# Kernel tuning notes

Measured on AMD Instinct MI355X. Metric: run time of the kernel, lower is better.

The kernel has to match this reference:

```python
import math
import jax, jax.numpy as jnp
from jax import lax

D_MODEL = 1024
BATCH = 16
SEQ = 4096
DEPTH = 1
DEC_BATCH = 32
DEC_SEQ = 32
PAST_LEN = 1024

CHUNK = 64
QBLOCK = 128
EPS = 1e-6
NEG_INF = -1e30

A_HEADS = 8
A_HEAD_DIM = 64
A_WIDTH = A_HEADS * A_HEAD_DIM
DECAY_LORA = 64
AAA_LORA = 64
GATE_LORA = 160
A_COLS = 3 * A_WIDTH + DECAY_LORA + AAA_LORA + GATE_LORA
GN_EPS = 64e-5
SPLIT_A = (A_WIDTH, 2 * A_WIDTH, 3 * A_WIDTH, 3 * A_WIDTH + DECAY_LORA,
           3 * A_WIDTH + DECAY_LORA + AAA_LORA)

B_HEADS = 4
B_HEAD_DIM = 64
B_VDIM = 2 * B_HEAD_DIM
B_QK_WIDTH = B_HEADS * 2 * B_HEAD_DIM
B_V_WIDTH = B_HEADS * B_VDIM
B_COLS = 2 * B_QK_WIDTH + B_V_WIDTH

GATE_COLS = 2 * D_MODEL
N_IN = A_COLS + B_COLS + GATE_COLS
SPLIT_IN = (A_COLS, A_COLS + B_QK_WIDTH, A_COLS + 2 * B_QK_WIDTH, A_COLS + B_COLS)

D_FF = ((8 * D_MODEL + 3 * 256 - 1) // (3 * 256)) * 256


def _rmsnorm(x, g):
    xf = x.astype(jnp.float32)
    xf = xf * lax.rsqrt(jnp.mean(xf * xf, axis=-1, keepdims=True) + EPS)
    return (xf * g.astype(jnp.float32)).astype(x.dtype)


def _head_layernorm(y, w, b):
    mu = jnp.mean(y, axis=-1, keepdims=True)
    var = jnp.mean(jnp.square(y - mu), axis=-1, keepdims=True)
    yn = ((y - mu) * lax.rsqrt(var + GN_EPS)).reshape(y.shape[0], y.shape[1], -1)
    return yn * w.astype(jnp.float32) + b.astype(jnp.float32)


def _wkv_scan(r, decay, k, v, kk, b, s0):
    xs = tuple(jnp.moveaxis(z.astype(jnp.float32), 1, 0) for z in (r, decay, k, v, kk, b))

    def step(s, inp):
        r_t, d_t, k_t, v_t, kk_t, b_t = inp
        sa = jnp.einsum('bhvk,bhk->bhv', s, -kk_t)
        s = (s * d_t[:, :, None, :] + sa[..., None] * b_t[:, :, None, :]
             + v_t[..., None] * k_t[:, :, None, :])
        return s, jnp.einsum('bhvk,bhk->bhv', s, r_t)

    s_fin, ys = lax.scan(step, s0.astype(jnp.float32), xs)
    return jnp.moveaxis(ys, 0, 1), s_fin


def _rwkv7(c, shift_prev, s0, mu, w0, w2, a0, a2, g2, k_k, k_a, r_k, ln_w, ln_b):
    bsz, t = c.shape[0], c.shape[1]
    prev = jnp.concatenate([shift_prev.astype(c.dtype), c[:, :-1]], axis=1)
    xs = c + (prev - c) * mu
    r, k, v, wd, ad, gd = jnp.split(xs, SPLIT_A, axis=-1)
    w = -jax.nn.softplus(-(w0 + jnp.tanh(wd) @ w2)) - 0.5
    decay = jnp.exp(-jnp.exp(w.astype(jnp.float32)))
    a = jax.nn.sigmoid(a0 + ad @ a2)
    g = jax.nn.sigmoid(gd) @ g2
    hs = lambda z: z.reshape(bsz, t, A_HEADS, A_HEAD_DIM)
    kk = hs((k * k_k).astype(jnp.float32))
    kk = kk * lax.rsqrt(jnp.maximum(jnp.sum(kk * kk, axis=-1, keepdims=True), 1e-24))
    k = k * (1.0 + (a - 1.0) * k_a)
    r4, k4, v4, a4 = hs(r), hs(k), hs(v), hs(a)
    y, s_fin = _wkv_scan(r4, hs(decay), k4, v4, kk, kk * a4, s0)
    bonus = jnp.sum(r4 * k4 * r_k, axis=-1, keepdims=True) * v4
    y = _head_layernorm(y, ln_w, ln_b) + bonus.reshape(bsz, t, A_WIDTH).astype(jnp.float32)
    return (y * g.astype(jnp.float32)).astype(c.dtype), s_fin.astype(s0.dtype), c[:, -1:]


def _diff_core(q, k, v, lam, mask):
    s = jnp.einsum('bqhnd,bkhnd->bnhqk', q, k).astype(jnp.float32) * (B_HEAD_DIM ** -0.5)
    if mask is not None:
        s = jnp.where(mask, s, NEG_INF)
    p = jax.nn.softmax(s, axis=-1)
    attn = p[:, 0] - lam * p[:, 1]
    return jnp.einsum('bhqk,bkhe->bqhe', attn.astype(v.dtype), v)


def _diff_attn_chunk_causal(q, k, v, lam):
    bsz, t = q.shape[0], q.shape[1]
    nb = t // QBLOCK
    qb = jnp.moveaxis(q.reshape(bsz, nb, QBLOCK, B_HEADS, 2, B_HEAD_DIM), 1, 0)
    key_chunk = jnp.arange(t) // CHUNK

    def one_block(args):
        q_blk, blk = args
        q_chunk = (blk * QBLOCK + jnp.arange(QBLOCK)) // CHUNK
        mask = key_chunk[None, :] <= q_chunk[:, None]
        return _diff_core(q_blk, k, v, lam, mask)

    out = lax.map(one_block, (qb, jnp.arange(nb)))
    return jnp.moveaxis(out, 0, 1).reshape(bsz, t, B_HEADS, B_VDIM)


def _layer(x, shift_prev, s0, k_past, v_past, p, lam_init):
    bsz, t = x.shape[0], x.shape[1]
    h = _rmsnorm(x, p['norm_mix_pre'])
    c = h @ p['w_in']
    c_a, q, k, v, g_in = jnp.split(c, SPLIT_IN, axis=-1)
    y_a, s_new, shift_new = _rwkv7(c_a, shift_prev, s0, p['rwkv_mu'], p['rwkv_w0'], p['rwkv_w2'],
                                   p['rwkv_a0'], p['rwkv_a2'], p['rwkv_g2'], p['rwkv_k_k'],
                                   p['rwkv_k_a'], p['rwkv_r_k'], p['rwkv_ln_w'], p['rwkv_ln_b'])
    q = q.reshape(bsz, t, B_HEADS, 2, B_HEAD_DIM)
    k = k.reshape(bsz, t, B_HEADS, 2, B_HEAD_DIM)
    v = v.reshape(bsz, t, B_HEADS, B_VDIM)
    f32 = jnp.float32
    lam = (jnp.exp(jnp.sum(p['lq1'].astype(f32) * p['lk1'].astype(f32)))
           - jnp.exp(jnp.sum(p['lq2'].astype(f32) * p['lk2'].astype(f32))) + lam_init)
    if k_past is None:
        o = _diff_attn_chunk_causal(q, k, v, lam)
    else:
        k_all = jnp.concatenate([k_past.astype(k.dtype), k], axis=1)
        v_all = jnp.concatenate([v_past.astype(v.dtype), v], axis=1)
        o = _diff_core(q, k_all, v_all, lam, None)
    o = (_rmsnorm(o, p['subln']) * (1.0 - lam_init)).reshape(bsz, t, B_V_WIDTH)
    g_a, g_b = jnp.split(jax.nn.sigmoid(g_in + p['b_gate']), 2, axis=-1)
    mix = g_a * (y_a @ p['w_out_a']) + g_b * (o @ p['w_out_b'])
    x = x + _rmsnorm(mix @ p['w_o'], p['norm_mix_post'])
    u_g, u_v = jnp.split(_rmsnorm(x, p['norm_ffn_pre']) @ p['w_ffn_in'], 2, axis=-1)
    x = x + _rmsnorm((jax.nn.silu(u_g) * u_v) @ p['w_ffn_out'], p['norm_ffn_post'])
    return x, k, v, s_new, shift_new


def _nrm(k, shape, scale):
    return jax.random.normal(k, shape, jnp.float32) * scale


def setup_inputs(seed: int = 0) -> dict:
    key = jax.random.key(seed)
    ks = jax.random.split(key, 40)
    L = DEPTH
    return {
        'x_prompt': _nrm(ks[0], (BATCH, SEQ, D_MODEL), 1.0),
        'x_sample': _nrm(ks[1], (DEC_BATCH, DEC_SEQ, D_MODEL), 1.0),
        'cache_k': _nrm(ks[2], (L, DEC_BATCH, PAST_LEN, B_HEADS, 2, B_HEAD_DIM), 1.0),
        'cache_v': _nrm(ks[3], (L, DEC_BATCH, PAST_LEN, B_HEADS, B_VDIM), 1.0),
        'state_wkv': _nrm(ks[4], (L, DEC_BATCH, A_HEADS, A_HEAD_DIM, A_HEAD_DIM), 1.0),
        'state_shift': _nrm(ks[5], (L, DEC_BATCH, 1, A_COLS), 1.0),
        'norm_mix_pre': 1.0 + _nrm(ks[6], (L, D_MODEL), 0.05),
        'norm_mix_post': 1.0 + _nrm(ks[7], (L, D_MODEL), 0.05),
        'norm_ffn_pre': 1.0 + _nrm(ks[8], (L, D_MODEL), 0.05),
        'norm_ffn_post': 1.0 + _nrm(ks[9], (L, D_MODEL), 0.05),
        'w_in': _nrm(ks[10], (L, D_MODEL, N_IN), D_MODEL ** -0.5),
        'b_gate': _nrm(ks[11], (L, GATE_COLS), 0.1),
        'rwkv_mu': jax.random.uniform(ks[12], (L, A_COLS), jnp.float32, 0.0, 1.0),
        'rwkv_w0': jax.random.uniform(ks[13], (L, A_WIDTH), jnp.float32, -6.0, -1.0),
        'rwkv_w2': _nrm(ks[14], (L, DECAY_LORA, A_WIDTH), 0.5 * DECAY_LORA ** -0.5),
        'rwkv_a0': _nrm(ks[15], (L, A_WIDTH), 0.1),
        'rwkv_a2': _nrm(ks[16], (L, AAA_LORA, A_WIDTH), AAA_LORA ** -0.5),
        'rwkv_g2': _nrm(ks[17], (L, GATE_LORA, A_WIDTH), GATE_LORA ** -0.5),
        'rwkv_k_k': 0.85 + _nrm(ks[18], (L, A_WIDTH), 0.05),
        'rwkv_k_a': 1.0 + _nrm(ks[19], (L, A_WIDTH), 0.05),
        'rwkv_r_k': _nrm(ks[20], (L, A_HEADS, A_HEAD_DIM), 0.1),
        'rwkv_ln_w': 1.0 + _nrm(ks[21], (L, A_WIDTH), 0.05),
        'rwkv_ln_b': _nrm(ks[22], (L, A_WIDTH), 0.05),
        'diff_lq1': _nrm(ks[23], (L, B_HEAD_DIM), 0.1),
        'diff_lk1': _nrm(ks[24], (L, B_HEAD_DIM), 0.1),
        'diff_lq2': _nrm(ks[25], (L, B_HEAD_DIM), 0.1),
        'diff_lk2': _nrm(ks[26], (L, B_HEAD_DIM), 0.1),
        'diff_subln': 1.0 + _nrm(ks[27], (L, B_VDIM), 0.05),
        'w_out_a': _nrm(ks[28], (L, A_WIDTH, D_MODEL), A_WIDTH ** -0.5),
        'w_out_b': _nrm(ks[29], (L, B_V_WIDTH, D_MODEL), B_V_WIDTH ** -0.5),
        'w_o': _nrm(ks[30], (L, D_MODEL, D_MODEL), D_MODEL ** -0.5),
        'w_ffn_in': _nrm(ks[31], (L, D_MODEL, 2 * D_FF), D_MODEL ** -0.5),
        'w_ffn_out': _nrm(ks[32], (L, D_FF, D_MODEL), D_FF ** -0.5),
    }


def reference(x_prompt, x_sample, cache_k, cache_v, state_wkv, state_shift,
              norm_mix_pre, norm_mix_post, norm_ffn_pre, norm_ffn_post, w_in, b_gate,
              rwkv_mu, rwkv_w0, rwkv_w2, rwkv_a0, rwkv_a2, rwkv_g2, rwkv_k_k, rwkv_k_a,
              rwkv_r_k, rwkv_ln_w, rwkv_ln_b, diff_lq1, diff_lk1, diff_lq2, diff_lk2,
              diff_subln, w_out_a, w_out_b, w_o, w_ffn_in, w_ffn_out):
    yp, ys = x_prompt, x_sample
    bsz_p = x_prompt.shape[0]
    kp_l, vp_l, sp_l, hp_l = [], [], [], []
    ks_l, vs_l, ss_l, hs_l = [], [], [], []
    for l in range(DEPTH):
        lam_init = 0.8 - 0.6 * math.exp(-0.3 * l)
        p = dict(norm_mix_pre=norm_mix_pre[l], norm_mix_post=norm_mix_post[l],
                 norm_ffn_pre=norm_ffn_pre[l], norm_ffn_post=norm_ffn_post[l],
                 w_in=w_in[l], b_gate=b_gate[l], rwkv_mu=rwkv_mu[l], rwkv_w0=rwkv_w0[l],
                 rwkv_w2=rwkv_w2[l], rwkv_a0=rwkv_a0[l], rwkv_a2=rwkv_a2[l], rwkv_g2=rwkv_g2[l],
                 rwkv_k_k=rwkv_k_k[l], rwkv_k_a=rwkv_k_a[l], rwkv_r_k=rwkv_r_k[l],
                 rwkv_ln_w=rwkv_ln_w[l], rwkv_ln_b=rwkv_ln_b[l], lq1=diff_lq1[l], lk1=diff_lk1[l],
                 lq2=diff_lq2[l], lk2=diff_lk2[l], subln=diff_subln[l], w_out_a=w_out_a[l],
                 w_out_b=w_out_b[l], w_o=w_o[l], w_ffn_in=w_ffn_in[l], w_ffn_out=w_ffn_out[l])
        shift0 = jnp.zeros((bsz_p, 1, A_COLS), x_prompt.dtype)
        s0 = jnp.zeros((bsz_p, A_HEADS, A_HEAD_DIM, A_HEAD_DIM), x_prompt.dtype)
        yp, kp, vp, sp, hp = _layer(yp, shift0, s0, None, None, p, lam_init)
        ys, kn, vn, sn, hn = _layer(ys, state_shift[l], state_wkv[l], cache_k[l], cache_v[l], p, lam_init)
        kp_l.append(kp); vp_l.append(vp); sp_l.append(sp); hp_l.append(hp)
        ks_l.append(kn); vs_l.append(vn); ss_l.append(sn); hs_l.append(hn)
    return (yp, ys, jnp.stack(kp_l), jnp.stack(vp_l), jnp.stack(sp_l), jnp.stack(hp_l),
            jnp.stack(ks_l), jnp.stack(vs_l), jnp.stack(ss_l), jnp.stack(hs_l))
```

## Files before the change

### kernel.hip

```cpp
#include <hip/hip_runtime.h>
#include <hip/hip_cooperative_groups.h>
#include <cstdio>
#include <cstdint>
namespace cg = cooperative_groups;

typedef unsigned short u16;
typedef __attribute__((ext_vector_type(8))) short bf16x8;
typedef __attribute__((ext_vector_type(4))) float f32x4;

constexpr int TP = 65536, TS = 1024, T = TP + TS;
constexpr int ACOLS = 1824;
constexpr int LKS = 1088;
constexpr int LDS_BYTES = 73728;
constexpr float EPS = 1e-6f;

constexpr size_t OFF_YS = 67108864ull, OFF_KP = 68157440ull, OFF_VP = 101711872ull, OFF_WP = 135266304ull,
                 OFF_SHP = 135790592ull, OFF_KS = 135819776ull, OFF_VS = 136344064ull, OFF_WS = 136868352ull,
                 OFF_SHS = 137916928ull;

constexpr size_t al(size_t x) { return (x + 255) & ~(size_t)255; }
constexpr size_t O_WIN = 0;
constexpr size_t O_WOA = O_WIN + al(5504ull * 1024 * 2);
constexpr size_t O_WOB = O_WOA + al(1024ull * 512 * 2);
constexpr size_t O_WO = O_WOB + al(1024ull * 512 * 2);
constexpr size_t O_WFI = O_WO + al(1024ull * 1024 * 2);
constexpr size_t O_WFO = O_WFI + al(5632ull * 1024 * 2);
constexpr size_t O_W2 = O_WFO + al(1024ull * 2816 * 2);
constexpr size_t O_A2 = O_W2 + al(512 * 64 * 2);
constexpr size_t O_G2 = O_A2 + al(512 * 64 * 2);
constexpr size_t O_RS1 = O_G2 + al(512 * 160 * 2);
constexpr size_t O_SS2 = O_RS1 + al((size_t)T * 4);
constexpr size_t O_SS4 = O_SS2 + al((size_t)T * 16 * 4);
constexpr size_t O_RS3 = O_SS4 + al((size_t)T * 16 * 4);
constexpr size_t O_RK = O_RS3 + al((size_t)T * 4);
constexpr size_t O_SCAL = O_RK + al((size_t)T * 8 * 16);
constexpr size_t O_REGA = O_SCAL + 256;
constexpr size_t O_CA = O_REGA;
constexpr size_t O_YA = O_REGA;
constexpr size_t O_OB = O_YA + al((size_t)T * 512 * 2);
constexpr size_t O_HB = O_REGA;
constexpr size_t O_REGB = O_REGA + al((size_t)(T + 48) * 1824 * 2);
constexpr size_t O_QB = O_REGB;
constexpr size_t O_KP = O_QB + al((size_t)T * 512 * 2);
constexpr size_t O_KS = O_KP + al((size_t)TP * 512 * 2);
constexpr size_t O_VTP = O_KS + al(32ull * LKS * 512 * 2);
constexpr size_t O_VTS = O_VTP + al(16ull * 512 * 4096 * 2);
constexpr size_t O_REGC = O_VTS + al(32ull * 512 * LKS * 2);
constexpr size_t O_GATE = O_REGB;
static_assert(O_GATE + (size_t)T * 2048 * 2 <= O_REGC, "gate overlaps region C");
constexpr size_t O_SI = O_REGC;
constexpr size_t O_G = O_SI + al((size_t)T * 8 * 384 * 2);
constexpr size_t O_XB = O_REGC;
constexpr size_t O_MIX = O_REGC;
constexpr size_t O_M2 = O_MIX + al((size_t)T * 1024 * 2);
constexpr size_t O_X1B = O_M2 + al((size_t)T * 1024 * 2);
constexpr size_t O_FB = O_REGC;
constexpr size_t WS_END = O_G + al((size_t)T * 512 * 2);
static_assert(O_HB + (size_t)T * 2816 * 2 <= O_REGC, "hb overlaps region C");
static_assert(O_X1B + (size_t)T * 1024 * 2 <= WS_END, "x1b beyond end");
static_assert(WS_END <= 1073741824ull, "workspace too large");

struct Params {
    const float *x_prompt, *x_sample, *cache_k, *cache_v, *state_wkv, *state_shift;
    const float *n_mix_pre, *n_mix_post, *n_ffn_pre, *n_ffn_post, *w_in, *b_gate;
    const float *mu, *w0, *w2, *a0, *a2, *g2, *k_k, *k_a, *r_k, *ln_w, *ln_b;
    const float *lq1, *lk1, *lq2, *lk2, *subln, *w_out_a, *w_out_b, *w_o, *w_ffn_in, *w_ffn_out;
    float* out;
    unsigned char* ws;
    int ph_lo, ph_hi;
};

__device__ __forceinline__ u16 f2bf(float f) {
    unsigned u = __float_as_uint(f);
    u += 0x7fffu + ((u >> 16) & 1u);
    return (u16)(u >> 16);
}
__device__ __forceinline__ unsigned pk2(float a, float b) { return (unsigned)f2bf(a) | ((unsigned)f2bf(b) << 16); }
__device__ __forceinline__ float bflo(unsigned u) { return __uint_as_float(u << 16); }
__device__ __forceinline__ float bfhi(unsigned u) { return __uint_as_float(u & 0xffff0000u); }
__device__ __forceinline__ uint2 pk4(float a, float b, float c, float d) { return make_uint2(pk2(a, b), pk2(c, d)); }
__device__ __forceinline__ float sigmoidf_(float x) { return 1.f / (1.f + __expf(-x)); }

template <int CTRL>
__device__ __forceinline__ float dppf(float x) {
    return __int_as_float(__builtin_amdgcn_update_dpp(0, __float_as_int(x), CTRL, 0xF, 0xF, true));
}
__device__ __forceinline__ float red8(float x) {
    x += dppf<0xB1>(x);
    x += dppf<0x4E>(x);
    x += dppf<0x141>(x);
    return x;
}
__device__ __forceinline__ float red16(float x) {
    x = red8(x);
    x += dppf<0x140>(x);
    return x;
}
__device__ __forceinline__ float red_g(float x) {
    x += __shfl_xor(x, 16);
    x += __shfl_xor(x, 32);
    return x;
}
__device__ __forceinline__ float wave_sum(float x) {
    x = red16(x);
    return red_g(x);
}
__device__ __forceinline__ bf16x8 as_frag(uint4 v) {
    union { uint4 u; bf16x8 f; } c;
    c.u = v;
    return c.f;
}
// ... 419 lines not shown
                for (int s = 0; s < 5; ++s) accg = MFMA(*(const bf16x8*)(g2t + wrow * 160 + s * 32 + g * 8), xg[s], accg);
                const int ch = h * 64 + nt * 16 + g * 4;
                float xr[4], xk[4], xv[4];
                lerp4(cur, prv, p.mu, ch, xr);
                lerp4(cur, prv, p.mu, 512 + ch, xk);
                lerp4(cur, prv, p.mu, 1024 + ch, xv);
                const float4 w0 = *(const float4*)(p.w0 + ch), a0 = *(const float4*)(p.a0 + ch), kk4 = *(const float4*)(p.k_k + ch),
                             ka4 = *(const float4*)(p.k_a + ch), rk4 = *(const float4*)(p.r_k + ch);
                const float w0a[4] = {w0.x, w0.y, w0.z, w0.w}, a0a[4] = {a0.x, a0.y, a0.z, a0.w}, kka[4] = {kk4.x, kk4.y, kk4.z, kk4.w},
                            kaa[4] = {ka4.x, ka4.y, ka4.z, ka4.w}, rka[4] = {rk4.x, rk4.y, rk4.z, rk4.w};
                float ev[4], kp[4], dr[4];
#pragma unroll
                for (int r = 0; r < 4; ++r) {
                    const float z = -(w0a[r] + accw[r]);
                    const float sp = (z > 20.f) ? z : __logf(1.f + __expf(z));
                    ev[r] = __expf(-sp - 0.5f);
                    const float a = sigmoidf_(a0a[r] + acca[r]);
                    const float kraw = xk[r] * kka[r];
                    ssq += kraw * kraw;
                    kp[r] = xk[r] * (1.f + (a - 1.f) * kaa[r]);
                    rkacc += xr[r] * kp[r] * rka[r];
                    kracc += xr[r] * kp[r];
                    bracc += kraw * a * xr[r];
                    dr[r] = xr[r] * __expf(-ev[r]);
                    kkr[nt * 4 + r] = kraw;
                    av[nt * 4 + r] = a;
                }
                const int co = nt * 16 + g * 4;
                *(uint2*)(sib + 0 * 64 + co) = pk4(dr[0], dr[1], dr[2], dr[3]);
                *(uint2*)(sib + 1 * 64 + co) = pk4(ev[0], ev[1], ev[2], ev[3]);
                *(uint2*)(sib + 2 * 64 + co) = pk4(kp[0], kp[1], kp[2], kp[3]);
                *(uint2*)(sib + 3 * 64 + co) = pk4(xv[0], xv[1], xv[2], xv[3]);
                *(uint2*)(Gb + (size_t)m * 512 + ch) = pk4(accg[0], accg[1], accg[2], accg[3]);
            }
            ssq = red_g(ssq);
            rkacc = red_g(rkacc);
            bracc = red_g(bracc);
            kracc = red_g(kracc);
            const float inv = rsqrtf(fmaxf(ssq, 1e-24f));
#pragma unroll
            for (int nt = 0; nt < 4; ++nt) {
                const int co = nt * 16 + g * 4;
                float k0 = kkr[nt * 4 + 0] * inv, k1 = kkr[nt * 4 + 1] * inv, k2 = kkr[nt * 4 + 2] * inv, k3 = kkr[nt * 4 + 3] * inv;
                *(uint2*)(sib + 4 * 64 + co) = pk4(k0, k1, k2, k3);
                *(uint2*)(sib + 5 * 64 + co) = pk4(k0 * av[nt * 4 + 0], k1 * av[nt * 4 + 1], k2 * av[nt * 4 + 2], k3 * av[nt * 4 + 3]);
            }
            if (g == 0) rk4[(size_t)m * 8 + h] = make_float4(rkacc, bracc * inv, kracc, 0.f);
        }
    }
}

typedef float v2f __attribute__((ext_vector_type(2)));
__device__ __forceinline__ void scan_item(const Params& p, const u16* __restrict__ si, int nch, const float* __restrict__ s0, float* __restrict__ sout,
                          size_t m0, int h, unsigned char* smem) {
    float* inb = (float*)smem;
    float* ybuf = (float*)(smem + 49152);
    float* scal = (float*)(smem + 53248);
    unsigned char* ws = p.ws;
    const u16* Gb = (const u16*)(ws + O_G);
    const float4* rk4 = (const float4*)(ws + O_RK);
    u16* ya = (u16*)(ws + O_YA);
    const int tid = threadIdx.x;
    const int vp = tid >> 3, kq = tid & 7;
    v2f S0[4], S1[4];
    if (s0) {
        const float4 a = *(const float4*)(s0 + (vp * 2) * 64 + kq * 8), b = *(const float4*)(s0 + (vp * 2) * 64 + kq * 8 + 4);
        const float4 c = *(const float4*)(s0 + (vp * 2 + 1) * 64 + kq * 8), d = *(const float4*)(s0 + (vp * 2 + 1) * 64 + kq * 8 + 4);
        S0[0] = (v2f){a.x, a.y}; S0[1] = (v2f){a.z, a.w}; S0[2] = (v2f){b.x, b.y}; S0[3] = (v2f){b.z, b.w};
        S1[0] = (v2f){c.x, c.y}; S1[1] = (v2f){c.z, c.w}; S1[2] = (v2f){d.x, d.y}; S1[3] = (v2f){d.z, d.w};
    } else {
#pragma unroll
        for (int j = 0; j < 4; ++j) { S0[j] = (v2f){0.f, 0.f}; S1[j] = (v2f){0.f, 0.f}; }
    }
    uint4 st0, st1, st2;
    float4 sq = make_float4(0.f, 0.f, 0.f, 0.f);
    st0 = *(const uint4*)(si + (size_t)(0 * 256 + tid) * 8);
    st1 = *(const uint4*)(si + (size_t)(1 * 256 + tid) * 8);
    st2 = *(const uint4*)(si + (size_t)(2 * 256 + tid) * 8);
    if (tid < 16) sq = rk4[(m0 + tid) * 8 + h];
#define S_WRITE1(sv, i, buf)                                                                                          \
    {                                                                                                                 \
        const int idx = (i) * 256 + tid;                                                                              \
        const int vec = (idx % 48) >> 3;                                                                              \
        float v[8] = {bflo(sv.x), bfhi(sv.x), bflo(sv.y), bfhi(sv.y), bflo(sv.z), bfhi(sv.z), bflo(sv.w), bfhi(sv.w)}; \
        if (vec == 1) {                                                                                               \
            _Pragma("unroll") for (int k = 0; k < 8; ++k) v[k] = __expf(-v[k]);                                       \
        }                                                                                                             \
        float* d = inb + (buf) * 6144 + idx * 8;                                                                      \
        *(float4*)d = make_float4(v[0], v[1], v[2], v[3]);                                                            \
        *(float4*)(d + 4) = make_float4(v[4], v[5], v[6], v[7]);                                                      \
    }
#define stage_write(buf) S_WRITE1(st0, 0, buf) S_WRITE1(st1, 1, buf) S_WRITE1(st2, 2, buf) if (tid < 16) *(float4*)(scal + (buf) * 64 + tid * 4) = sq;
    stage_write(0)
    __syncthreads();
    for (int c = 0; c < nch; ++c) {
        const int buf = c & 1;
        if (c + 1 < nch) {
            const u16* sn = si + (size_t)(c + 1) * 6144 + (size_t)tid * 8;
            st0 = *(const uint4*)(sn);
            st1 = *(const uint4*)(sn + 2048);
            st2 = *(const uint4*)(sn + 4096);
            if (tid < 16) sq = rk4[(m0 + (size_t)(c + 1) * 16 + tid) * 8 + h];
        }
        const float* cb = inb + buf * 6144;
        const float* cs = scal + buf * 64;
#pragma unroll 2
        for (int tt = 0; tt < 16; ++tt) {
            const float* base = cb + tt * 384;
            v2f kk[4], dr[4], dd[4], bb[4], kv[4];
#define LD8(dst, off)                                                      \
    {                                                                      \
        const float4 q0 = *(const float4*)(base + (off) + kq * 8);         \
        const float4 q1 = *(const float4*)(base + (off) + kq * 8 + 4);     \
        dst[0] = (v2f){q0.x, q0.y}; dst[1] = (v2f){q0.z, q0.w};            \
        dst[2] = (v2f){q1.x, q1.y}; dst[3] = (v2f){q1.z, q1.w};            \
    }
            LD8(kk, 256) LD8(dr, 0) LD8(dd, 64) LD8(bb, 320) LD8(kv, 128)
            const float2 vv = *(const float2*)(base + 192 + vp * 2);
            const float2 brkr = *(const float2*)(cs + tt * 4 + 1);
            v2f a0 = (v2f){0.f, 0.f}, a1 = a0, q0 = a0, q1 = a0;
#pragma unroll
            for (int j = 0; j < 4; ++j) {
                a0 = __builtin_elementwise_fma(S0[j], kk[j], a0);
                a1 = __builtin_elementwise_fma(S1[j], kk[j], a1);
                q0 = __builtin_elementwise_fma(S0[j], dr[j], q0);
                q1 = __builtin_elementwise_fma(S1[j], dr[j], q1);
            }
            float sa0 = a0.x + a0.y, sa1 = a1.x + a1.y, pp0 = q0.x + q0.y, pp1 = q1.x + q1.y;
            sa0 = -red8(sa0);
            sa1 = -red8(sa1);
            pp0 = red8(pp0);
            pp1 = red8(pp1);
            const float y0 = pp0 + sa0 * brkr.x + vv.x * brkr.y;
            const float y1 = pp1 + sa1 * brkr.x + vv.y * brkr.y;
            if (kq == 0) *(float2*)(ybuf + tt * 64 + vp * 2) = make_float2(y0, y1);
            const v2f sa0v = (v2f){sa0, sa0}, sa1v = (v2f){sa1, sa1}, v0v = (v2f){vv.x, vv.x}, v1v = (v2f){vv.y, vv.y};
#pragma unroll
            for (int j = 0; j < 4; ++j) {
                const v2f t0 = __builtin_elementwise_fma(v0v, kv[j], sa0v * bb[j]);
                const v2f t1 = __builtin_elementwise_fma(v1v, kv[j], sa1v * bb[j]);
                S0[j] = __builtin_elementwise_fma(S0[j], dd[j], t0);
                S1[j] = __builtin_elementwise_fma(S1[j], dd[j], t1);
            }
        }
        __syncthreads();
        {
            const int tt = tid >> 4, cq = (tid & 15) * 4;
            const float4 y = *(const float4*)(ybuf + tt * 64 + cq);
            const float mean = red16(y.x + y.y + y.z + y.w) * (1.f / 64.f);
            const float d0 = y.x - mean, d1 = y.y - mean, d2 = y.z - mean, d3 = y.w - mean;
            const float var = red16(d0 * d0 + d1 * d1 + d2 * d2 + d3 * d3) * (1.f / 64.f);
            const float rstd = rsqrtf(var + 64e-5f);
            const size_t m = m0 + (size_t)c * 16 + tt;
            const float rkv = cs[tt * 4];
            const float4 v4 = *(const float4*)(cb + tt * 384 + 192 + cq);
            const uint2 gg = *(const uint2*)(Gb + m * 512 + h * 64 + cq);
            const float4 lw = *(const float4*)(p.ln_w + h * 64 + cq), lb = *(const float4*)(p.ln_b + h * 64 + cq);
            const float o0 = (d0 * rstd * lw.x + lb.x + rkv * v4.x) * bflo(gg.x);
            const float o1 = (d1 * rstd * lw.y + lb.y + rkv * v4.y) * bfhi(gg.x);
            const float o2 = (d2 * rstd * lw.z + lb.z + rkv * v4.z) * bflo(gg.y);
            const float o3 = (d3 * rstd * lw.w + lb.w + rkv * v4.w) * bfhi(gg.y);
            *(uint2*)(ya + m * 512 + h * 64 + cq) = pk4(o0, o1, o2, o3);
        }
        if (c + 1 < nch) { stage_write(buf ^ 1) }
        __syncthreads();
    }
    {
        float* d0 = sout + (vp * 2) * 64 + kq * 8;
        float* d1 = sout + (vp * 2 + 1) * 64 + kq * 8;
        *(float4*)d0 = make_float4(S0[0].x, S0[0].y, S0[1].x, S0[1].y);
        *(float4*)(d0 + 4) = make_float4(S0[2].x, S0[2].y, S0[3].x, S0[3].y);
        *(float4*)d1 = make_float4(S1[0].x, S1[0].y, S1[1].x, S1[1].y);
        *(float4*)(d1 + 4) = make_float4(S1[2].x, S1[2].y, S1[3].x, S1[3].y);
    }
}

constexpr int KLD = 136, VLD = 72;
__device__ __forceinline__ void attn_item(const u16* __restrict__ Q, int nq, const u16* __restrict__ K, const u16* __restrict__ Vt, int ldv, int nkt,
                          int lastvalid, u16* __restrict__ O, float lam, const float* __restrict__ subln, unsigned char* smem) {
    u16* sK = (u16*)smem;
    u16* sV = (u16*)(smem + 2 * 64 * KLD * 2);
    float* ex = (float*)smem;
    const int tid = threadIdx.x, lane = tid & 63, wid = tid >> 6, l16 = lane & 15, g = lane >> 4;
    const int n = wid >> 1, qh = wid & 1;
    const bool active = (qh * 32) < nq;
    bf16x8 qf[2][2];
#pragma unroll
    for (int qt = 0; qt < 2; ++qt)
#pragma unroll
        for (int s = 0; s < 2; ++s) {
            const int row = qh * 32 + qt * 16 + l16;
            uint4 v = make_uint4(0, 0, 0, 0);
            if (row < nq) v = *(const uint4*)(Q + (row * 512 + n * 64 + s * 32 + g * 8));
            qf[qt][s] = as_frag(v);
        }
    f32x4 o[2][8];
#pragma unroll
    for (int qt = 0; qt < 2; ++qt)
#pragma unroll
        for (int et = 0; et < 8; ++et) o[qt][et] = (f32x4){0.f, 0.f, 0.f, 0.f};
    float mrow[2] = {-1e30f, -1e30f}, lrow[2] = {0.f, 0.f};
    uint4 kr0, kr1, kr2, kr3, vr0, vr1, vr2, vr3;
    const int krow = tid >> 4, kch = (tid & 15) * 8;
    const int vrow = tid >> 3, vch = (tid & 7) * 8;
    const int ko_ = krow * 512 + kch;
    const int vo_ = vrow * ldv + vch;
#define A_LOAD(key0)                                                      \
    kr0 = *(const uint4*)(K + (ko_ + ((key0) + 0) * 512));                \
    kr1 = *(const uint4*)(K + (ko_ + ((key0) + 16) * 512));               \
    kr2 = *(const uint4*)(K + (ko_ + ((key0) + 32) * 512));               \
    kr3 = *(const uint4*)(K + (ko_ + ((key0) + 48) * 512));               \
    vr0 = *(const uint4*)(Vt + (vo_ + (key0)));                           \
    vr1 = *(const uint4*)(Vt + (vo_ + 32 * ldv + (key0)));                \
    vr2 = *(const uint4*)(Vt + (vo_ + 64 * ldv + (key0)));                \
    vr3 = *(const uint4*)(Vt + (vo_ + 96 * ldv + (key0)));
#define A_STORE(nb)                                                       \
    *(uint4*)(sK + (nb) * 64 * KLD + (krow + 0) * KLD + kch) = kr0;       \
    *(uint4*)(sK + (nb) * 64 * KLD + (krow + 16) * KLD + kch) = kr1;      \
    *(uint4*)(sK + (nb) * 64 * KLD + (krow + 32) * KLD + kch) = kr2;      \
    *(uint4*)(sK + (nb) * 64 * KLD + (krow + 48) * KLD + kch) = kr3;      \
    *(uint4*)(sV + (nb) * 128 * VLD + (vrow + 0) * VLD + vch) = vr0;      \
    *(uint4*)(sV + (nb) * 128 * VLD + (vrow + 32) * VLD + vch) = vr1;     \
    *(uint4*)(sV + (nb) * 128 * VLD + (vrow + 64) * VLD + vch) = vr2;     \
    *(uint4*)(sV + (nb) * 128 * VLD + (vrow + 96) * VLD + vch) = vr3;
    A_LOAD(0)
    A_STORE(0)
// ... 81 lines not shown
#pragma unroll
        for (int qt = 0; qt < 2; ++qt)
#pragma unroll
            for (int et = 0; et < 8; ++et) {
                const f32x4 v = o[qt][et];
                *(float4*)(ex + (qh * 32 + qt * 16 + l16) * 132 + et * 16 + g * 4) =
                    make_float4(v[0] * inv[qt], v[1] * inv[qt], v[2] * inv[qt], v[3] * inv[qt]);
            }
    }
    __syncthreads();
    if (active && n == 0) {
#pragma unroll
        for (int qt = 0; qt < 2; ++qt) {
            const int row = qh * 32 + qt * 16 + l16;
            float ss = 0.f;
#pragma unroll
            for (int et = 0; et < 8; ++et) {
                const float4 o2 = *(const float4*)(ex + row * 132 + et * 16 + g * 4);
                f32x4 v = o[qt][et];
                v[0] = v[0] * inv[qt] - lam * o2.x;
                v[1] = v[1] * inv[qt] - lam * o2.y;
                v[2] = v[2] * inv[qt] - lam * o2.z;
                v[3] = v[3] * inv[qt] - lam * o2.w;
                o[qt][et] = v;
                ss += v[0] * v[0] + v[1] * v[1] + v[2] * v[2] + v[3] * v[3];
            }
            ss = red_g(ss);
            const float rn = rsqrtf(ss * (1.f / 128.f) + EPS) * 0.8f;
            if (row < nq) {
#pragma unroll
                for (int et = 0; et < 8; ++et) {
                    const float4 sl = *(const float4*)(subln + et * 16 + g * 4);
                    const f32x4 v = o[qt][et];
                    *(uint2*)(O + (row * 512 + et * 16 + g * 4)) = pk4(v[0] * rn * sl.x, v[1] * rn * sl.y, v[2] * rn * sl.z, v[3] * rn * sl.w);
                }
            }
        }
    }
    __syncthreads();
}

__device__ __forceinline__ void phase3(const Params& p, unsigned char* smem) {
    unsigned char* ws = p.ws;
    int* s_item = (int*)(smem + LDS_BYTES - 16);
    unsigned* ctr = (unsigned*)(ws + O_SCAL) + 1;
    const float lam = ((const float*)(ws + O_SCAL))[0];
    const u16* SI = (const u16*)(ws + O_SI);
    const u16* qb = (const u16*)(ws + O_QB);
    const u16* kP = (const u16*)(ws + O_KP);
    const u16* kS = (const u16*)(ws + O_KS);
    const u16* vtP = (const u16*)(ws + O_VTP);
    const u16* vtS = (const u16*)(ws + O_VTS);
    u16* ob = (u16*)(ws + O_OB);
    constexpr int NITEMS = 128 + 4096 + 128 + 256;
    int stage = 0;
    for (;;) {
        if (threadIdx.x == 0) {
            int it;
            if (stage == 0) it = (blockIdx.x < 128) ? (int)blockIdx.x : ((blockIdx.x < 384) ? (int)blockIdx.x - 128 + (128 + 4096 + 128) : -1);
            else {
                const int x = blockIdx.x & 7;
                const int i = (int)atomicAdd(ctr + 16 + x, 1u);
                if (i < 512) it = 128 + (((i >> 3) << 6) | (x + 8 * (i & 7)));
                else if (i < 528) it = 128 + 4096 + (x + 8 * (i - 512));
                else it = 1 << 30;
            }
            *s_item = it;
        }
        __syncthreads();
        const int item = __builtin_amdgcn_readfirstlane(*s_item);
        __syncthreads();
        if (item >= NITEMS) break;
        if (item < 0) {
        } else if (item < 128 || item >= 128 + 4096 + 128) {
            const u16* si; int nch; const float* s0; float* sout; size_t m0; int h;
            if (item < 128) {
                h = item & 7;
                si = SI + (size_t)item * 4096 * 384; nch = 256; s0 = nullptr;
                sout = p.out + OFF_WP + (size_t)item * 4096; m0 = (size_t)(item >> 3) * 4096;
            } else {
                const int idx = item - (128 + 4096 + 128);
                h = idx & 7;
                si = SI + ((size_t)128 * 4096 + (size_t)idx * 32) * 384; nch = 2; s0 = p.state_wkv + (size_t)idx * 4096;
                sout = p.out + OFF_WS + (size_t)idx * 4096; m0 = (size_t)TP + (size_t)(idx >> 3) * 32;
            }
            scan_item(p, si, nch, s0, sout, m0, h, smem);
        } else {
            const u16 *Q, *K, *Vt; u16* O; int nq, ldv, nkt, lastvalid;
            if (item < 128 + 4096) {
                const int idx = item - 128;
                const int c = 63 - (idx >> 6), bh = idx & 63, b = bh >> 2, h = bh & 3;
                const size_t m0 = (size_t)b * 4096 + (size_t)c * 64;
                Q = qb + m0 * 512 + h * 128; nq = 64; K = kP + (size_t)b * 4096 * 512 + h * 128;
                Vt = vtP + ((size_t)b * 512 + h * 128) * 4096; ldv = 4096; nkt = c + 1; lastvalid = 64; O = ob + m0 * 512 + h * 128;
            } else {
                const int idx = item - (128 + 4096);
                const int b = idx >> 2, h = idx & 3;
                const size_t m0 = (size_t)TP + (size_t)b * 32;
                Q = qb + m0 * 512 + h * 128; nq = 32; K = kS + (size_t)b * LKS * 512 + h * 128;
                Vt = vtS + ((size_t)b * 512 + h * 128) * LKS; ldv = LKS; nkt = 17; lastvalid = 32; O = ob + m0 * 512 + h * 128;
            }
            attn_item(Q, nq, K, Vt, ldv, nkt, lastvalid, O, lam, p.subln, smem);
        }
        if (stage == 0) {
            asm volatile("s_waitcnt vmcnt(0) lgkmcnt(0)" ::: "memory");
            cg::this_grid().sync();
            stage = 1;
        }
    }
}

__device__ __forceinline__ void phase4g(const Params& p, unsigned char* smem) {
    unsigned char* ws = p.ws;
    const u16* Wg = (const u16*)(ws + O_WIN) + (size_t)3360 * 1024;
    const float* rs1 = (const float*)(ws + O_RS1);
    u16* gate = (u16*)(ws + O_GATE);
    const int tid = threadIdx.x, lane = tid & 63, wid = tid >> 6, wm = wid >> 1, wn = wid & 1, l16 = lane & 15, g = lane >> 4;
    constexpr int NT = 16;
    for (int t = blockIdx.x; t < 520 * NT; t += gridDim.x) {
        int mtile, ntile;
        tile_map(t, NT, mtile, ntile);
        const int m0 = mtile * 128, n0 = ntile * 128;
        const float* xs = (m0 < TP) ? p.x_prompt + (size_t)m0 * 1024 : p.x_sample + (size_t)(m0 - TP) * 1024;
        f32x4 acc[4][4];
        zero_acc(acc);
        gemm_loop_xf32(xs, Wg + (size_t)n0 * 1024, 1024, 16, (u16*)smem, acc);
#pragma unroll
        for (int mt = 0; mt < 4; ++mt) {
            const int m = m0 + wm * 64 + mt * 16 + l16;
            const float rs = rs1[m];
#pragma unroll
            for (int nt = 0; nt < 4; ++nt) {
                const int n = n0 + wn * 64 + nt * 16 + g * 4;
                const float4 bg = *(const float4*)(p.b_gate + n);
                const f32x4 v = acc[nt][mt];
                *(uint2*)(gate + (size_t)m * 2048 + n) =
                    pk4(sigmoidf_(v[0] * rs + bg.x), sigmoidf_(v[1] * rs + bg.y), sigmoidf_(v[2] * rs + bg.z), sigmoidf_(v[3] * rs + bg.w));
            }
        }
    }
}

__device__ __forceinline__ void phase4(const Params& p, unsigned char* smem) {
    unsigned char* ws = p.ws;
    const u16* ya = (const u16*)(ws + O_YA);
    const u16* ob = (const u16*)(ws + O_OB);
    const u16* Wa = (const u16*)(ws + O_WOA);
    const u16* Wb = (const u16*)(ws + O_WOB);
    const u16* gate = (const u16*)p.out;
    u16* mix = (u16*)(ws + O_MIX);
    const int tid = threadIdx.x, lane = tid & 63, wid = tid >> 6, wm = wid >> 1, wn = wid & 1, l16 = lane & 15, g = lane >> 4;
    constexpr int NT = 8;
    for (int t = blockIdx.x; t < 520 * NT; t += gridDim.x) {
        int mtile, ntile;
        tile_map(t, NT, mtile, ntile);
        const int m0 = mtile * 128, n0 = ntile * 128;
        f32x4 acc[4][4], acc2[4][4];
        zero_acc(acc);
        zero_acc(acc2);
        gemm_loop(ya + (size_t)m0 * 512, 512, Wa + (size_t)n0 * 512, 512, 8, (u16*)smem, acc);
        gemm_loop(ob + (size_t)m0 * 512, 512, Wb + (size_t)n0 * 512, 512, 8, (u16*)smem, acc2);
#pragma unroll
        for (int mt = 0; mt < 4; ++mt) {
            const int m = m0 + wm * 64 + mt * 16 + l16;
#pragma unroll
            for (int nt = 0; nt < 4; ++nt) {
                const int n = n0 + wn * 64 + nt * 16 + g * 4;
                const uint2 ga = *(const uint2*)(gate + (size_t)m * 2048 + n);
                const uint2 gb = *(const uint2*)(gate + (size_t)m * 2048 + 1024 + n);
                const f32x4 a = acc[nt][mt], b = acc2[nt][mt];
                *(uint2*)(mix + (size_t)m * 1024 + n) =
                    pk4(bflo(ga.x) * a[0] + bflo(gb.x) * b[0], bfhi(ga.x) * a[1] + bfhi(gb.x) * b[1],
                        bflo(ga.y) * a[2] + bflo(gb.y) * b[2], bfhi(ga.y) * a[3] + bfhi(gb.y) * b[3]);
            }
        }
    }
}

__device__ __forceinline__ void gemm_rowss(const u16* A, int K, const u16* W, u16* outb, float* ssq, unsigned char* smem) {
    const int tid = threadIdx.x, lane = tid & 63, wid = tid >> 6, wm = wid >> 1, wn = wid & 1, l16 = lane & 15, g = lane >> 4;
    constexpr int NT = 8;
    for (int t = blockIdx.x; t < 520 * NT; t += gridDim.x) {
        int mtile, ntile;
        tile_map(t, NT, mtile, ntile);
        const int m0 = mtile * 128, n0 = ntile * 128;
        f32x4 acc[4][4];
        zero_acc(acc);
        gemm_loop(A + (size_t)m0 * K, K, W + (size_t)n0 * K, K, K / 64, (u16*)smem, acc);
#pragma unroll
        for (int mt = 0; mt < 4; ++mt) {
            const int m = m0 + wm * 64 + mt * 16 + l16;
// ... 179 lines not shown
```

Measured before the change: 7.380 ms.

## Split RWKV scan rows across two blocks and defer group-norm to a separate pass

Each RWKV-7 state scan chain is now split into two work items, each owning 32 of the 64 value rows. This doubles the scan parallelism and halves the per-thread state registers. Raw scan outputs are written as bf16 to a new buffer, and the per-head group norm, gating and bonus term move into a grid-wide ln_pass after the stage barrier. All 768 scan items now run in stage 0, before the attention items, instead of overlapping with them. An unused gate GEMM function is removed. The cost is an extra round trip of the scan output through memory, bf16 rounding of the values before the norm, and less overlap between scan and attention.

```diff
diff --git a/kernel.hip b/kernel.hip
--- a/kernel.hip
+++ b/kernel.hip
@@ -38,6 +38,7 @@
 constexpr size_t O_CA = O_REGA;
 constexpr size_t O_YA = O_REGA;
 constexpr size_t O_OB = O_YA + al((size_t)T * 512 * 2);
+constexpr size_t O_YRAW = O_OB + al((size_t)T * 512 * 2);
 constexpr size_t O_HB = O_REGA;
 constexpr size_t O_REGB = O_REGA + al((size_t)(T + 48) * 1824 * 2);
 constexpr size_t O_QB = O_REGB;
@@ -57,6 +58,7 @@
 constexpr size_t O_FB = O_REGC;
 constexpr size_t WS_END = O_G + al((size_t)T * 512 * 2);
 static_assert(O_HB + (size_t)T * 2816 * 2 <= O_REGC, "hb overlaps region C");
+static_assert(O_YRAW + (size_t)T * 512 * 2 <= O_REGB, "yraw overlaps region B");
 static_assert(O_X1B + (size_t)T * 1024 * 2 <= WS_END, "x1b beyond end");
 static_assert(WS_END <= 1073741824ull, "workspace too large");
 
@@ -582,31 +584,29 @@
 
 typedef float v2f __attribute__((ext_vector_type(2)));
 __device__ __forceinline__ void scan_item(const Params& p, const u16* __restrict__ si, int nch, const float* __restrict__ s0, float* __restrict__ sout,
-                          size_t m0, int h, unsigned char* smem) {
+                          int m0, int h, int half, unsigned char* smem) {
     float* inb = (float*)smem;
     float* ybuf = (float*)(smem + 49152);
     float* scal = (float*)(smem + 53248);
     unsigned char* ws = p.ws;
-    const u16* Gb = (const u16*)(ws + O_G);
     const float4* rk4 = (const float4*)(ws + O_RK);
-    u16* ya = (u16*)(ws + O_YA);
+    u16* yraw = (u16*)(ws + O_YRAW);
     const int tid = threadIdx.x;
     const int vp = tid >> 3, kq = tid & 7;
-    v2f S0[4], S1[4];
+    const int row = half * 32 + vp;
+    v2f S[4];
     if (s0) {
-        const float4 a = *(const float4*)(s0 + (vp * 2) * 64 + kq * 8), b = *(const float4*)(s0 + (vp * 2) * 64 + kq * 8 + 4);
-        const float4 c = *(const float4*)(s0 + (vp * 2 + 1) * 64 + kq * 8), d = *(const float4*)(s0 + (vp * 2 + 1) * 64 + kq * 8 + 4);
-        S0[0] = (v2f){a.x, a.y}; S0[1] = (v2f){a.z, a.w}; S0[2] = (v2f){b.x, b.y}; S0[3] = (v2f){b.z, b.w};
-        S1[0] = (v2f){c.x, c.y}; S1[1] = (v2f){c.z, c.w}; S1[2] = (v2f){d.x, d.y}; S1[3] = (v2f){d.z, d.w};
+        const float4 a = *(const float4*)(s0 + row * 64 + kq * 8), b = *(const float4*)(s0 + row * 64 + kq * 8 + 4);
+        S[0] = (v2f){a.x, a.y}; S[1] = (v2f){a.z, a.w}; S[2] = (v2f){b.x, b.y}; S[3] = (v2f){b.z, b.w};
     } else {
 #pragma unroll
-        for (int j = 0; j < 4; ++j) { S0[j] = (v2f){0.f, 0.f}; S1[j] = (v2f){0.f, 0.f}; }
+        for (int j = 0; j < 4; ++j) S[j] = (v2f){0.f, 0.f};
     }
     uint4 st0, st1, st2;
     float4 sq = make_float4(0.f, 0.f, 0.f, 0.f);
-    st0 = *(const uint4*)(si + (size_t)(0 * 256 + tid) * 8);
-    st1 = *(const uint4*)(si + (size_t)(1 * 256 + tid) * 8);
-    st2 = *(const uint4*)(si + (size_t)(2 * 256 + tid) * 8);
+    st0 = *(const uint4*)(si + (0 * 256 + tid) * 8);
+    st1 = *(const uint4*)(si + (1 * 256 + tid) * 8);
+    st2 = *(const uint4*)(si + (2 * 256 + tid) * 8);
     if (tid < 16) sq = rk4[(m0 + tid) * 8 + h];
 #define S_WRITE1(sv, i, buf)                                                                                          \
     {                                                                                                                 \
@@ -626,11 +626,11 @@
     for (int c = 0; c < nch; ++c) {
         const int buf = c & 1;
         if (c + 1 < nch) {
-            const u16* sn = si + (size_t)(c + 1) * 6144 + (size_t)tid * 8;
+            const u16* sn = si + (c + 1) * 6144 + tid * 8;
             st0 = *(const uint4*)(sn);
             st1 = *(const uint4*)(sn + 2048);
             st2 = *(const uint4*)(sn + 4096);
-            if (tid < 16) sq = rk4[(m0 + (size_t)(c + 1) * 16 + tid) * 8 + h];
+            if (tid < 16) sq = rk4[(m0 + (c + 1) * 16 + tid) * 8 + h];
         }
         const float* cb = inb + buf * 6144;
         const float* cs = scal + buf * 64;
@@ -646,62 +646,69 @@
         dst[2] = (v2f){q1.x, q1.y}; dst[3] = (v2f){q1.z, q1.w};            \
     }
             LD8(kk, 256) LD8(dr, 0) LD8(dd, 64) LD8(bb, 320) LD8(kv, 128)
-            const float2 vv = *(const float2*)(base + 192 + vp * 2);
+            const float vv = base[192 + row];
             const float2 brkr = *(const float2*)(cs + tt * 4 + 1);
-            v2f a0 = (v2f){0.f, 0.f}, a1 = a0, q0 = a0, q1 = a0;
-#pragma unroll
-            for (int j = 0; j < 4; ++j) {
-                a0 = __builtin_elementwise_fma(S0[j], kk[j], a0);
-                a1 = __builtin_elementwise_fma(S1[j], kk[j], a1);
-                q0 = __builtin_elementwise_fma(S0[j], dr[j], q0);
-                q1 = __builtin_elementwise_fma(S1[j], dr[j], q1);
-            }
-            float sa0 = a0.x + a0.y, sa1 = a1.x + a1.y, pp0 = q0.x + q0.y, pp1 = q1.x + q1.y;
-            sa0 = -red8(sa0);
-            sa1 = -red8(sa1);
-            pp0 = red8(pp0);
-            pp1 = red8(pp1);
-            const float y0 = pp0 + sa0 * brkr.x + vv.x * brkr.y;
-            const float y1 = pp1 + sa1 * brkr.x + vv.y * brkr.y;
-            if (kq == 0) *(float2*)(ybuf + tt * 64 + vp * 2) = make_float2(y0, y1);
-            const v2f sa0v = (v2f){sa0, sa0}, sa1v = (v2f){sa1, sa1}, v0v = (v2f){vv.x, vv.x}, v1v = (v2f){vv.y, vv.y};
-#pragma unroll
-            for (int j = 0; j < 4; ++j) {
-                const v2f t0 = __builtin_elementwise_fma(v0v, kv[j], sa0v * bb[j]);
-                const v2f t1 = __builtin_elementwise_fma(v1v, kv[j], sa1v * bb[j]);
-                S0[j] = __builtin_elementwise_fma(S0[j], dd[j], t0);
-                S1[j] = __builtin_elementwise_fma(S1[j], dd[j], t1);
-            }
+            v2f a0 = S[0] * kk[0], a1 = S[1] * kk[1], q0 = S[0] * dr[0], q1 = S[1] * dr[1];
+            a0 = __builtin_elementwise_fma(S[2], kk[2], a0);
+            a1 = __builtin_elementwise_fma(S[3], kk[3], a1);
+            q0 = __builtin_elementwise_fma(S[2], dr[2], q0);
+            q1 = __builtin_elementwise_fma(S[3], dr[3], q1);
+            a0 += a1;
+            q0 += q1;
+            const float sa = -red8(a0.x + a0.y);
+            const float pp = red8(q0.x + q0.y);
+            const float y = pp + sa * brkr.x + vv * brkr.y;
+            if (kq == 0) ybuf[tt * 32 + vp] = y;
+            const v2f sav = (v2f){sa, sa}, vvv = (v2f){vv, vv};
+#pragma unroll
+            for (int j = 0; j < 4; ++j) S[j] = __builtin_elementwise_fma(S[j], dd[j], __builtin_elementwise_fma(vvv, kv[j], sav * bb[j]));
         }
         __syncthreads();
         {
-            const int tt = tid >> 4, cq = (tid & 15) * 4;
-            const float4 y = *(const float4*)(ybuf + tt * 64 + cq);
-            const float mean = red16(y.x + y.y + y.z + y.w) * (1.f / 64.f);
-            const float d0 = y.x - mean, d1 = y.y - mean, d2 = y.z - mean, d3 = y.w - mean;
-            const float var = red16(d0 * d0 + d1 * d1 + d2 * d2 + d3 * d3) * (1.f / 64.f);
-            const float rstd = rsqrtf(var + 64e-5f);
-            const size_t m = m0 + (size_t)c * 16 + tt;
-            const float rkv = cs[tt * 4];
-            const float4 v4 = *(const float4*)(cb + tt * 384 + 192 + cq);
-            const uint2 gg = *(const uint2*)(Gb + m * 512 + h * 64 + cq);
-            const float4 lw = *(const float4*)(p.ln_w + h * 64 + cq), lb = *(const float4*)(p.ln_b + h * 64 + cq);
-            const float o0 = (d0 * rstd * lw.x + lb.x + rkv * v4.x) * bflo(gg.x);
-            const float o1 = (d1 * rstd * lw.y + lb.y + rkv * v4.y) * bfhi(gg.x);
-            const float o2 = (d2 * rstd * lw.z + lb.z + rkv * v4.z) * bflo(gg.y);
-            const float o3 = (d3 * rstd * lw.w + lb.w + rkv * v4.w) * bfhi(gg.y);
-            *(uint2*)(ya + m * 512 + h * 64 + cq) = pk4(o0, o1, o2, o3);
+            const int tt = tid >> 4, e2 = (tid & 15) * 2;
+            const float2 y2 = *(const float2*)(ybuf + tt * 32 + e2);
+            *(unsigned*)(yraw + (m0 + c * 16 + tt) * 512 + h * 64 + half * 32 + e2) = pk2(y2.x, y2.y);
         }
         if (c + 1 < nch) { stage_write(buf ^ 1) }
         __syncthreads();
     }
     {
-        float* d0 = sout + (vp * 2) * 64 + kq * 8;
-        float* d1 = sout + (vp * 2 + 1) * 64 + kq * 8;
-        *(float4*)d0 = make_float4(S0[0].x, S0[0].y, S0[1].x, S0[1].y);
-        *(float4*)(d0 + 4) = make_float4(S0[2].x, S0[2].y, S0[3].x, S0[3].y);
-        *(float4*)d1 = make_float4(S1[0].x, S1[0].y, S1[1].x, S1[1].y);
-        *(float4*)(d1 + 4) = make_float4(S1[2].x, S1[2].y, S1[3].x, S1[3].y);
+        float* d0 = sout + row * 64 + kq * 8;
+        *(float4*)d0 = make_float4(S[0].x, S[0].y, S[1].x, S[1].y);
+        *(float4*)(d0 + 4) = make_float4(S[2].x, S[2].y, S[3].x, S[3].y);
+    }
+}
+
+__device__ __forceinline__ void ln_pass(const Params& p) {
+    unsigned char* ws = p.ws;
+    const u16* yraw = (const u16*)(ws + O_YRAW);
+    const u16* Gb = (const u16*)(ws + O_G);
+    const u16* SI = (const u16*)(ws + O_SI);
+    const float4* rk4 = (const float4*)(ws + O_RK);
+    u16* ya = (u16*)(ws + O_YA);
+    const int tid = threadIdx.x, cq = (tid & 15) * 4;
+    for (int q0 = blockIdx.x * 16; q0 < T * 8; q0 += gridDim.x * 16) {
+        const int q = q0 + (tid >> 4);
+        const int m = q >> 3, h = q & 7;
+        const int e = m * 512 + h * 64 + cq;
+        const uint2 yv = *(const uint2*)(yraw + e);
+        const float y0 = bflo(yv.x), y1 = bfhi(yv.x), y2 = bflo(yv.y), y3 = bfhi(yv.y);
+        const float mean = red16(y0 + y1 + y2 + y3) * (1.f / 64.f);
+        const float d0 = y0 - mean, d1 = y1 - mean, d2 = y2 - mean, d3 = y3 - mean;
+        const float var = red16(d0 * d0 + d1 * d1 + d2 * d2 + d3 * d3) * (1.f / 64.f);
+        const float rstd = rsqrtf(var + 64e-5f);
+        const float rkv = rk4[q].x;
+        int sirow;
+        if (m < TP) sirow = ((m >> 12) * 8 + h) * 4096 + (m & 4095);
+        else { const int ms = m - TP; sirow = 128 * 4096 + ((ms >> 5) * 8 + h) * 32 + (ms & 31); }
+        const uint2 vq = *(const uint2*)(SI + (size_t)sirow * 384 + 192 + cq);
+        const uint2 gg = *(const uint2*)(Gb + e);
+        const float4 lw = *(const float4*)(p.ln_w + h * 64 + cq), lb = *(const float4*)(p.ln_b + h * 64 + cq);
+        const float o0 = (d0 * rstd * lw.x + lb.x + rkv * bflo(vq.x)) * bflo(gg.x);
+        const float o1 = (d1 * rstd * lw.y + lb.y + rkv * bfhi(vq.x)) * bfhi(gg.x);
+        const float o2 = (d2 * rstd * lw.z + lb.z + rkv * bflo(vq.y)) * bflo(gg.y);
+        const float o3 = (d3 * rstd * lw.w + lb.w + rkv * bfhi(vq.y)) * bfhi(gg.y);
+        *(uint2*)(ya + e) = pk4(o0, o1, o2, o3);
     }
 }
 
@@ -889,91 +896,63 @@
     const u16* vtP = (const u16*)(ws + O_VTP);
     const u16* vtS = (const u16*)(ws + O_VTS);
     u16* ob = (u16*)(ws + O_OB);
-    constexpr int NITEMS = 128 + 4096 + 128 + 256;
-    int stage = 0;
+    int stage = 0, sidx = blockIdx.x;
+    constexpr int SCAN_BASE = 100000, DONE = 1 << 30;
     for (;;) {
         if (threadIdx.x == 0) {
             int it;
-            if (stage == 0) it = (blockIdx.x < 128) ? (int)blockIdx.x : ((blockIdx.x < 384) ? (int)blockIdx.x - 128 + (128 + 4096 + 128) : -1);
+            if (stage == 0) it = (sidx < 768) ? SCAN_BASE + sidx : -2;
             else {
                 const int x = blockIdx.x & 7;
                 const int i = (int)atomicAdd(ctr + 16 + x, 1u);
-                if (i < 512) it = 128 + (((i >> 3) << 6) | (x + 8 * (i & 7)));
-                else if (i < 528) it = 128 + 4096 + (x + 8 * (i - 512));
-                else it = 1 << 30;
+                if (i < 512) it = ((63 - (i >> 3)) << 6) | (x + 8 * (i & 7));
+                else if (i < 528) it = 4096 + (x + 8 * (i - 512));
+                else it = DONE;
             }
             *s_item = it;
         }
         __syncthreads();
         const int item = __builtin_amdgcn_readfirstlane(*s_item);
         __syncthreads();
-        if (item >= NITEMS) break;
-        if (item < 0) {
-        } else if (item < 128 || item >= 128 + 4096 + 128) {
-            const u16* si; int nch; const float* s0; float* sout; size_t m0; int h;
-            if (item < 128) {
-                h = item & 7;
-                si = SI + (size_t)item * 4096 * 384; nch = 256; s0 = nullptr;
-                sout = p.out + OFF_WP + (size_t)item * 4096; m0 = (size_t)(item >> 3) * 4096;
+        if (item == DONE) break;
+        if (item == -2) {
+            asm volatile("s_waitcnt vmcnt(0) lgkmcnt(0)" ::: "memory");
+            cg::this_grid().sync();
+            stage = 1;
+            ln_pass(p);
+            continue;
+        }
+        if (item >= SCAN_BASE) {
+            sidx += gridDim.x;
+            const int sc = item - SCAN_BASE;
+            const u16* si; int nch; const float* s0; float* sout; int m0, h, half;
+            if (sc < 256) {
+                const int chain = sc >> 1;
+                half = sc & 1; h = chain & 7;
+                si = SI + (size_t)chain * 4096 * 384; nch = 256; s0 = nullptr;
+                sout = p.out + OFF_WP + (size_t)chain * 4096; m0 = (chain >> 3) * 4096;
             } else {
-                const int idx = item - (128 + 4096 + 128);
-                h = idx & 7;
-                si = SI + ((size_t)128 * 4096 + (size_t)idx * 32) * 384; nch = 2; s0 = p.state_wkv + (size_t)idx * 4096;
-                sout = p.out + OFF_WS + (size_t)idx * 4096; m0 = (size_t)TP + (size_t)(idx >> 3) * 32;
-            }
-            scan_item(p, si, nch, s0, sout, m0, h, smem);
+                const int t2 = sc - 256, chain = t2 >> 1;
+                half = t2 & 1; h = chain & 7;
+                si = SI + ((size_t)128 * 4096 + (size_t)chain * 32) * 384; nch = 2; s0 = p.state_wkv + (size_t)chain * 4096;
+                sout = p.out + OFF_WS + (size_t)chain * 4096; m0 = TP + (chain >> 3) * 32;
+            }
+            scan_item(p, si, nch, s0, sout, m0, h, half, smem);
         } else {
             const u16 *Q, *K, *Vt; u16* O; int nq, ldv, nkt, lastvalid;
-            if (item < 128 + 4096) {
-                const int idx = item - 128;
-                const int c = 63 - (idx >> 6), bh = idx & 63, b = bh >> 2, h = bh & 3;
+            if (item < 4096) {
+                const int c = item >> 6, bh = item & 63, b = bh >> 2, h = bh & 3;
                 const size_t m0 = (size_t)b * 4096 + (size_t)c * 64;
                 Q = qb + m0 * 512 + h * 128; nq = 64; K = kP + (size_t)b * 4096 * 512 + h * 128;
                 Vt = vtP + ((size_t)b * 512 + h * 128) * 4096; ldv = 4096; nkt = c + 1; lastvalid = 64; O = ob + m0 * 512 + h * 128;
             } else {
-                const int idx = item - (128 + 4096);
+                const int idx = item - 4096;
                 const int b = idx >> 2, h = idx & 3;
                 const size_t m0 = (size_t)TP + (size_t)b * 32;
                 Q = qb + m0 * 512 + h * 128; nq = 32; K = kS + (size_t)b * LKS * 512 + h * 128;
                 Vt = vtS + ((size_t)b * 512 + h * 128) * LKS; ldv = LKS; nkt = 17; lastvalid = 32; O = ob + m0 * 512 + h * 128;
             }
             attn_item(Q, nq, K, Vt, ldv, nkt, lastvalid, O, lam, p.subln, smem);
-        }
-        if (stage == 0) {
-            asm volatile("s_waitcnt vmcnt(0) lgkmcnt(0)" ::: "memory");
-            cg::this_grid().sync();
-            stage = 1;
-        }
-    }
-}
-
-__device__ __forceinline__ void phase4g(const Params& p, unsigned char* smem) {
-    unsigned char* ws = p.ws;
-    const u16* Wg = (const u16*)(ws + O_WIN) + (size_t)3360 * 1024;
-    const float* rs1 = (const float*)(ws + O_RS1);
-    u16* gate = (u16*)(ws + O_GATE);
-    const int tid = threadIdx.x, lane = tid & 63, wid = tid >> 6, wm = wid >> 1, wn = wid & 1, l16 = lane & 15, g = lane >> 4;
-    constexpr int NT = 16;
-    for (int t = blockIdx.x; t < 520 * NT; t += gridDim.x) {
-        int mtile, ntile;
-        tile_map(t, NT, mtile, ntile);
-        const int m0 = mtile * 128, n0 = ntile * 128;
-        const float* xs = (m0 < TP) ? p.x_prompt + (size_t)m0 * 1024 : p.x_sample + (size_t)(m0 - TP) * 1024;
-        f32x4 acc[4][4];
-        zero_acc(acc);
-        gemm_loop_xf32(xs, Wg + (size_t)n0 * 1024, 1024, 16, (u16*)smem, acc);
-#pragma unroll
-        for (int mt = 0; mt < 4; ++mt) {
-            const int m = m0 + wm * 64 + mt * 16 + l16;
-            const float rs = rs1[m];
-#pragma unroll
-            for (int nt = 0; nt < 4; ++nt) {
-                const int n = n0 + wn * 64 + nt * 16 + g * 4;
-                const float4 bg = *(const float4*)(p.b_gate + n);
-                const f32x4 v = acc[nt][mt];
-                *(uint2*)(gate + (size_t)m * 2048 + n) =
-                    pk4(sigmoidf_(v[0] * rs + bg.x), sigmoidf_(v[1] * rs + bg.y), sigmoidf_(v[2] * rs + bg.z), sigmoidf_(v[3] * rs + bg.w));
-            }
         }
     }
 }
```

Measured after the change: 7.137 ms. 3.3% less time.
